# Performance work log

Measured on AMD Instinct MI355X. Metric: run time of the kernel, lower is better.

## Reference

```python
import math
import jax
import jax.numpy as jnp
from jax import lax
import numpy as np

D_MODEL = 1024
BATCH = 8
SEQ = 4096
DEPTH = 2

CTX_LEN = 256
GRID_W = 64
ROPE_BASE = 10000.0
F32 = jnp.float32
NEG_INF = -1e30
LN_EPS = 1e-6

HY_W = 256
HY_ORDER = 2
HY_DIRS = 2
HY_EMB = 33
HY_FFN = 64
HY_MIN_DECAY = math.log(1e-2) / 1.5
HY_MAX_DECAY = math.log(1e-2) / 0.3

SWA_HEADS = 4
SWA_KV = 2
SWA_HD = 64
SWA_WIN = 128
SWA_BLOCK = 128

RW_HEADS = 4
RW_HD = 64
RW_W = RW_HEADS * RW_HD
RW_DECAY_R = 64
RW_AAA_R = 64
RW_GATE_R = 128
RW_GN_EPS = 64e-5

DF_HEADS = 4
DF_HD = 32
DF_VD = 2 * DF_HD
DF_W = DF_HEADS * DF_VD
DF_BLOCK = 128

N_BRANCH = 4
BR_W = 256
D_FF = 2816
DN_ALPHA = (2 * DEPTH) ** 0.25
DN_BETA = (8 * DEPTH) ** -0.25

SWA_SIZES = (SWA_HEADS * SWA_HD, SWA_KV * SWA_HD, SWA_KV * SWA_HD)
RW_SIZES = (RW_W, RW_W, RW_W, RW_DECAY_R, RW_DECAY_R, RW_AAA_R, RW_GATE_R, RW_GATE_R)
DF_SIZES = (DF_W, DF_W, DF_W)
IN_SIZES = (3 * HY_W, sum(SWA_SIZES), sum(RW_SIZES), sum(DF_SIZES), N_BRANCH * D_MODEL)
IN_COLS = sum(IN_SIZES)


def split_at(t, sizes):
    return jnp.split(t, np.cumsum(sizes)[:-1].tolist(), axis=-1)


def layer_norm(x, g=None, b=None):
    xf = x.astype(F32)
    mu = jnp.mean(xf, -1, keepdims=True)
    var = jnp.mean(jnp.square(xf - mu), -1, keepdims=True)
    y = (xf - mu) * lax.rsqrt(var + LN_EPS)
    if g is not None:
        y = y * g + b
    return y.astype(x.dtype)


def modulate(x, shift, scale):
    return layer_norm(x) * (1 + scale) + shift


def dwconv3(x, w, b):
    xp = jnp.pad(x, ((0, 0), (1, 1), (0, 0)))
    return xp[:, :-2] * w[0] + x * w[1] + xp[:, 2:] * w[2] + b


def axial_rope(x):
    L, d = x.shape[1], x.shape[-1]
    rows = L // GRID_W
    row = jnp.repeat(jnp.arange(rows), GRID_W)
    col = jnp.tile(jnp.arange(GRID_W), rows)
    nf = d // 4
    inv = ROPE_BASE ** (-jnp.arange(nf, dtype=F32) / nf)
    bshape = (L,) + (1,) * (x.ndim - 3) + (nf,)
    xf = x.astype(F32)
    out = []
    for half, pos in enumerate((row, col)):
        ang = (pos.astype(F32)[:, None] * inv[None, :]).reshape(bshape)
        cos, sin = jnp.cos(ang), jnp.sin(ang)
        xh = xf[..., half * 2 * nf:(half + 1) * 2 * nf]
        x1, x2 = xh[..., :nf], xh[..., nf:]
        out += [x1 * cos - x2 * sin, x1 * sin + x2 * cos]
    return jnp.concatenate(out, -1).astype(x.dtype)


def sink_softmax(logit_list, sink_b):
    lead = logit_list[0].shape[:-1]
    z = jnp.concatenate([t.astype(F32) for t in logit_list]
                        + [jnp.broadcast_to(sink_b.astype(F32), lead + (1,))], -1)
    return jax.nn.softmax(z, -1)[..., :-1]


def hyena_spectrum(L, w1, b1, w2, b2, w3, freq):
    t = jnp.linspace(0.0, 1.0, L, dtype=F32)[:, None]
    bands = (HY_EMB - 1) // 2
    w = 2.0 * math.pi * jnp.arange(L, dtype=F32) / L
    fb = jnp.linspace(1e-4, bands - 1, bands, dtype=F32)
    ang = w[:, None] * fb[None, :]
    z = jnp.concatenate([t, jnp.cos(ang), -jnp.sin(ang)], -1)
    fr = freq.astype(F32)
    hdn = jnp.sin(fr * (z @ w1.astype(F32) + b1.astype(F32)))
    hdn = jnp.sin(fr * (hdn @ w2.astype(F32) + b2.astype(F32)))
    filt = (hdn @ w3.astype(F32)).reshape(L, HY_ORDER, HY_DIRS, HY_W)
    deltas = jnp.abs(jnp.linspace(HY_MIN_DECAY, HY_MAX_DECAY, HY_W, dtype=F32))
    filt = filt * jnp.exp(-t * deltas[None, :])[:, None, None, :]
    filt = filt / jnp.sum(jnp.abs(filt), axis=(0, 2), keepdims=True)
    fwd, bwd = filt[:, :, 0], filt[:, :, 1]
    kern = jnp.concatenate([fwd, jnp.zeros_like(fwd[:1]), bwd[:0:-1]], axis=0)
    return jnp.fft.rfft(kern, axis=0)


def fft_longconv(z, kf, bias):
    L = z.shape[1]
    zf = jnp.fft.rfft(z.astype(F32), n=2 * L, axis=1)
    y = jnp.fft.irfft(zf * kf[None], n=2 * L, axis=1)[:, :L]
    return (y + z * bias).astype(z.dtype)


def hyena_mix(p, conv_w, conv_b, kf, bias):
    v, x1, x2 = jnp.split(dwconv3(p, conv_w, conv_b), 3, -1)
    zz = x1 * fft_longconv(v, kf[:, 0], bias[0])
    return x2 * fft_longconv(zz, kf[:, 1], bias[1])


def hyena_branch(p, pc, need_ctx, conv_w, conv_b, fw1, fb1, fw2, fb2, fw3, ffreq, bias):
    kf = hyena_spectrum(p.shape[1], fw1, fb1, fw2, fb2, fw3, ffreq)
    y = hyena_mix(p, conv_w, conv_b, kf, bias)
    yc = None
    if need_ctx:
        kfc = hyena_spectrum(pc.shape[1], fw1, fb1, fw2, fb2, fw3, ffreq)
        yc = hyena_mix(pc, conv_w, conv_b, kfc, bias)
    return y, yc


def swa_latent(q, k, v, kc, vc, sink):
    B, L = q.shape[:2]
    nb = L // SWA_BLOCK
    G = SWA_HEADS // SWA_KV
    scale = SWA_HD ** -0.5
    qb = q.reshape(B, nb, SWA_BLOCK, SWA_KV, G, SWA_HD)

    def band(t):
        tp = jnp.pad(t, ((0, 0), (SWA_BLOCK, SWA_BLOCK), (0, 0), (0, 0)))
        tp = tp.reshape(B, nb + 2, SWA_BLOCK, SWA_KV, SWA_HD)
        return jnp.concatenate([tp[:, :-2], tp[:, 1:-1], tp[:, 2:]], axis=2)

    kb, vb = band(k), band(v)
    s_loc = jnp.einsum('bnqkgd,bnskd->bnkgqs', qb, kb).astype(F32) * scale
    s_ctx = jnp.einsum('bnqkgd,bckd->bnkgqc', qb, kc).astype(F32) * scale
    blk = jnp.arange(nb)[:, None, None]
    qpos = blk * SWA_BLOCK + jnp.arange(SWA_BLOCK)[None, :, None]
    kpos = (blk - 1) * SWA_BLOCK + jnp.arange(3 * SWA_BLOCK)[None, None, :]
    valid = (jnp.abs(kpos - qpos) <= SWA_WIN) & (kpos >= 0) & (kpos < L)
    s_loc = jnp.where(valid[None, :, None, None], s_loc, NEG_INF)
    p = sink_softmax([s_loc, s_ctx], sink.reshape(SWA_KV, G)[:, :, None, None])
    nl = 3 * SWA_BLOCK
    o = (jnp.einsum('bnkgqs,bnskd->bnqkgd', p[..., :nl].astype(v.dtype), vb)
         + jnp.einsum('bnkgqc,bckd->bnqkgd', p[..., nl:].astype(v.dtype), vc))
    return o.reshape(B, L, SWA_HEADS * SWA_HD)


def swa_context(qc, kc, vc, sink):
    B, C = qc.shape[:2]
    G = SWA_HEADS // SWA_KV
    qg = qc.reshape(B, C, SWA_KV, G, SWA_HD)
    s = jnp.einsum('bqkgd,bckd->bkgqc', qg, kc).astype(F32) * SWA_HD ** -0.5
    p = sink_softmax([s], sink.reshape(SWA_KV, G)[:, :, None, None])
    o = jnp.einsum('bkgqc,bckd->bqkgd', p.astype(vc.dtype), vc)
    return o.reshape(B, C, SWA_HEADS * SWA_HD)


def swa_branch(p, pc, need_ctx, sink):
    B, L = p.shape[:2]
    C = pc.shape[1]
    q, k, v = split_at(p, SWA_SIZES)
    qc, kc, vc = split_at(pc, SWA_SIZES)
    q = axial_rope(q.reshape(B, L, SWA_HEADS, SWA_HD))
    k = axial_rope(k.reshape(B, L, SWA_KV, SWA_HD))
    v = v.reshape(B, L, SWA_KV, SWA_HD)
    kc = kc.reshape(B, C, SWA_KV, SWA_HD)
    vc = vc.reshape(B, C, SWA_KV, SWA_HD)
    y = swa_latent(q, k, v, kc, vc, sink)
    yc = swa_context(qc.reshape(B, C, SWA_HEADS, SWA_HD), kc, vc, sink) if need_ctx else None
    return y, yc


def rwkv_streams(p, mu, w0, w2, a0, a2, g2, k_k, k_a):
    B, L = p.shape[:2]
    pp = jnp.pad(p, ((0, 0), (1, 1), (0, 0)))
    p = p + (0.5 * (pp[:, :-2] + pp[:, 2:]) - p) * mu
    r, k, v, wd_f, wd_b, ad, gd_f, gd_b = split_at(p, RW_SIZES)

    def heads(t):
        return t.reshape(B, L, RW_HEADS, RW_HD)

    def decay(wd, w0d, w2d):
        wlog = -jax.nn.softplus(-(w0d + jnp.tanh(wd) @ w2d)) - 0.5
        return jnp.exp(-jnp.exp(wlog.astype(F32)))

    a = jax.nn.sigmoid(a0 + ad @ a2)
    kk = heads(k * k_k).astype(F32)
    kk = kk / jnp.maximum(jnp.sqrt(jnp.sum(kk * kk, -1, keepdims=True)), 1e-12)
    k = k * (1 + (a - 1) * k_a)
    g_f = jax.nn.sigmoid(gd_f) @ g2[0]
    g_b = jax.nn.sigmoid(gd_b) @ g2[1]
    return (heads(r), heads(k), heads(v), kk, heads(a),
            heads(decay(wd_f, w0[0], w2[0])), heads(decay(wd_b, w0[1], w2[1])),
            heads(g_f), heads(g_b))


def rwkv_scan(state0, r, dec, k, v, kk, a, reverse, emit):
    xs = tuple(jnp.moveaxis(t.astype(F32), 1, 0) for t in (r, dec, k, v, kk, a))

    def step(S, inp):
        r_t, w_t, k_t, v_t, kk_t, a_t = inp
        sa = jnp.einsum('bhvk,bhk->bhv', S, -kk_t)
        S = (S * w_t[:, :, None, :] + sa[..., None] * (kk_t * a_t)[:, :, None, :]
             + v_t[..., None] * k_t[:, :, None, :])
        return S, (jnp.einsum('bhvk,bhk->bhv', S, r_t) if emit else None)

    S, out = lax.scan(step, state0, xs, reverse=reverse)
    return S, (jnp.moveaxis(out, 0, 1) if emit else None)


def rwkv_out(o_f, o_b, r, k, v, g_f, g_b, r_k, lnx_g, lnx_b):
    B, L = r.shape[:2]
    gam = lnx_g.reshape(RW_HEADS, RW_HD)
    bet = lnx_b.reshape(RW_HEADS, RW_HD)

    def gn(o):
        mu = jnp.mean(o, -1, keepdims=True)
        var = jnp.mean(jnp.square(o - mu), -1, keepdims=True)
        return (o - mu) * lax.rsqrt(var + RW_GN_EPS) * gam + bet

    bonus = jnp.sum(r * k * r_k, -1, keepdims=True) * v
    y = (gn(o_f) + bonus) * g_f + (gn(o_b) + bonus) * g_b
    return y.reshape(B, L, RW_W).astype(v.dtype)


def rwkv_branch(p, pc, need_ctx, mu, w0, w2, a0, a2, g2, k_k, k_a, r_k, lnx_g, lnx_b):
    r, k, v, kk, a, d_f, d_b, g_f, g_b = rwkv_streams(p, mu, w0, w2, a0, a2, g2, k_k, k_a)
    rc, kc, vc, kkc, ac, dc_f, dc_b, gc_f, gc_b = rwkv_streams(pc, mu, w0, w2, a0, a2, g2, k_k, k_a)
    S0 = jnp.zeros((p.shape[0], RW_HEADS, RW_HD, RW_HD), F32)
    Sf, oc_f = rwkv_scan(S0, rc, dc_f, kc, vc, kkc, ac, False, need_ctx)
    Sb, oc_b = rwkv_scan(S0, rc, dc_b, kc, vc, kkc, ac, True, need_ctx)
    _, o_f = rwkv_scan(Sf, r, d_f, k, v, kk, a, False, True)
# ... rest of the reference not shown
```

## Files before the change

kernel.hip:

```cpp
#include <hip/hip_runtime.h>
#include <hip/hip_cooperative_groups.h>
#include <cstdio>
#include <cstdint>
namespace cg = cooperative_groups;

#define DI __device__ __forceinline__
typedef unsigned short bf16_t;
typedef short bf16x8 __attribute__((ext_vector_type(8)));
typedef float f32x4 __attribute__((ext_vector_type(4)));

constexpr int D = 1024, NB = 8, SL = 4096, CL = 256;
constexpr int ML = NB * SL, MC = NB * CL, MT = ML + MC;
constexpr int KEYS = SL + CL;
constexpr int NTHR = 512;
constexpr float DN_ALPHA = 1.41421356237f;
constexpr size_t UNIT = (size_t)MT * 512;

constexpr size_t WB_IN = 0;
constexpr size_t WB_GATE = WB_IN + (size_t)3328 * 1024 * 2;
constexpr size_t WB_BR = WB_GATE + (size_t)4096 * 1024 * 2;
constexpr size_t WB_OUT = WB_BR + (size_t)4 * 1024 * 256 * 2;
constexpr size_t WB_UP = WB_OUT + (size_t)1024 * 1024 * 2;
constexpr size_t WB_DOWN = WB_UP + (size_t)5632 * 1024 * 2;
constexpr size_t WB_END = WB_DOWN + (size_t)1024 * 2816 * 2;
constexpr size_t OFF_KF = WB_END;
constexpr size_t OFF_HC = OFF_KF + (size_t)512 * 8192 * 8;
constexpr size_t OFF_MISC = OFF_HC + (size_t)MC * D * 4;
constexpr size_t MISC_MOD = OFF_MISC;
constexpr size_t MISC_TW = MISC_MOD + (size_t)2 * 9 * 6144 * 4;
constexpr size_t MISC_RAWC = MISC_TW + 4096 * 8;
constexpr size_t MISC_GCTX = MISC_RAWC + (size_t)256 * 1024 * 4;
constexpr size_t MISC_RWW = MISC_GCTX + (size_t)512 * 512 * 4;
constexpr size_t RWW_F = MISC_RWW, RWW_B = RWW_F + 256 * 64 * 2, RWW_A = RWW_B + 256 * 64 * 2, RWW_GF = RWW_A + 256 * 64 * 2, RWW_GB = RWW_GF + 256 * 128 * 2;
constexpr size_t OFF_R = OFF_MISC + (size_t)4 * 1024 * 1024;
constexpr size_t MISC_BAR = OFF_R - 256;
static_assert(RWW_GB + 256 * 128 * 2 <= MISC_BAR, "misc overflow");
constexpr size_t R_YHY = OFF_R, R_YSW = OFF_R + UNIT, R_YDF = OFF_R + 2 * UNIT;
constexpr size_t R_PHY = OFF_R + 3 * UNIT;
constexpr size_t R_PSW = OFF_R + 6 * UNIT;
constexpr size_t R_VTSW = R_PSW + (size_t)MT * 384 * 2;
constexpr size_t R_PDF = OFF_R + 8 * UNIT;
constexpr size_t R_VTDF = OFF_R + 10 * UNIT;
constexpr size_t R_PRW = OFF_R + 11 * UNIT;
constexpr size_t R_STR = R_PRW + (size_t)MT * 1216 * 2;
constexpr size_t R_G = R_STR + 7 * UNIT;
constexpr size_t R_END = R_G + 2 * UNIT;
constexpr size_t R_RAWF = OFF_R;
constexpr size_t R_OF = R_PHY, R_OB = R_PHY + UNIT;
constexpr size_t R_URE = R_PSW;
constexpr size_t R_YRW = R_VTDF;
constexpr size_t R_ACC = R_PRW;
constexpr size_t R_U = R_STR;
constexpr size_t R_HID = OFF_R;
static_assert(R_END <= (size_t)512 * 1024 * 1024, "ws overflow");
static_assert((size_t)MT * 2816 * 2 <= 11 * UNIT, "hid");

constexpr int SMEM_BYTES = 136 * 1024;

struct Params {
  const float* in[43];
  float* out;
  char* ws;
};

DI int my_tid() { int t = (int)__builtin_amdgcn_workitem_id_x(); asm volatile("" : "+v"(t)); return t; }
DI unsigned f2bf(float f) { unsigned u = __float_as_uint(f); u += 0x7fffu + ((u >> 16) & 1u); return u >> 16; }
DI float bf2f(unsigned h) { return __uint_as_float(h << 16); }
typedef __bf16 bf16v2_t __attribute__((ext_vector_type(2)));
typedef float f32v2_t __attribute__((ext_vector_type(2)));
DI unsigned pack2(float lo, float hi) { f32v2_t v = {lo, hi}; bf16v2_t b = __builtin_convertvector(v, bf16v2_t); return __builtin_bit_cast(unsigned, b); }

DI float bflo(unsigned w) { return __uint_as_float(w << 16); }
DI float bfhi(unsigned w) { return __uint_as_float(w & 0xffff0000u); }
DI float sigmoidf_(float x) { return 1.f / (1.f + __expf(-x)); }
DI float siluf_(float x) { return x / (1.f + __expf(-x)); }
DI float wave_sum(float v) {
#pragma unroll
  for (int o = 32; o >= 1; o >>= 1) v += __shfl_xor(v, o);
  return v;
}
template <int CTRL> DI float dpp_mov(float v) {
  return __int_as_float(__builtin_amdgcn_update_dpp(0, __float_as_int(v), CTRL, 0xf, 0xf, false));
}
DI float sum16(float v) {
  v += dpp_mov<0xB1>(v);
  v += dpp_mov<0x4E>(v);
  v += dpp_mov<0x141>(v);
  v += dpp_mov<0x140>(v);
  return v;
}
// ... 86 lines not shown
#pragma unroll
      for (int i = 0; i < 6; ++i) { __builtin_amdgcn_sched_group_barrier(0x200, 1, 0); __builtin_amdgcn_sched_group_barrier(0x020, 1, 0); __builtin_amdgcn_sched_group_barrier(0x008, 2, 0); }
      __builtin_amdgcn_sched_barrier(0);
      lds_barrier();
      READF(fa0, fb0, 1, 0);
      READF(fa1, fb1, 1, 1);
      MMA(fa0, fb0);
#pragma unroll
      for (int i = 0; i < 4 + NTW; ++i) { __builtin_amdgcn_sched_group_barrier(0x100, 1, 0); __builtin_amdgcn_sched_group_barrier(0x008, 2, 0); }
      __builtin_amdgcn_sched_barrier(0);
      if (kt + 2 < nk) SSTORE(R1, 0);
      if (kt + 4 < nk) GLOAD(R1, (kt + 4) * 64);
      MMA(fa1, fb1);
#pragma unroll
      for (int i = 0; i < 6; ++i) { __builtin_amdgcn_sched_group_barrier(0x200, 1, 0); __builtin_amdgcn_sched_group_barrier(0x020, 1, 0); __builtin_amdgcn_sched_group_barrier(0x008, 2, 0); }
      __builtin_amdgcn_sched_barrier(0);
      lds_barrier();
      if (kt + 2 < nk) READF(fa0, fb0, 0, 0);
    }
  } else {
    lds_barrier();
    for (int kt = 0; kt < nk; ++kt) {
      const int st = kt & 1;
      if (kt + 1 < nk) GLOAD(R0, (kt + 1) * 64);
      __builtin_amdgcn_sched_barrier(0);
      COMPUTE(st);
      __builtin_amdgcn_sched_barrier(0);
      if (kt + 1 < nk) SSTORE(R0, st ^ 1);
      lds_barrier();
    }
  }
}

DI bool next_tile(int i, int MTILES, int NTILES, int& mt, int& nt) {
  const int xcd = blockIdx.x & 7, slot = blockIdx.x >> 3, nslot = gridDim.x >> 3;
  const int m_lo = (MTILES * xcd) >> 3, m_hi = (MTILES * (xcd + 1)) >> 3, Mloc = m_hi - m_lo;
  const int q = i * nslot + slot;
  if (q >= Mloc * NTILES) return false;
  const int gidx = q / (4 * NTILES), m0 = gidx * 4;
  const int rows = (Mloc - m0) < 4 ? (Mloc - m0) : 4;
  const int within = q - gidx * 4 * NTILES;
  nt = within / rows; mt = m_lo + m0 + within % rows;
  return true;
}

struct RowPlain { long base; DI long operator()(int r) const { return base + r; } };
struct RowHalo { long rowbase; int t0; int len; DI long operator()(int r) const { int t = t0 + r; return (t >= 0 && t < len) ? rowbase + t : -1; } };

template <int NTW> DI void zero_acc(f32x4 (&acc)[4][NTW]) {
#pragma unroll
  for (int i = 0; i < 4; ++i)
#pragma unroll
    for (int j = 0; j < NTW; ++j) acc[i][j] = (f32x4){0.f, 0.f, 0.f, 0.f};
}

DI void cvt_unit(const float* __restrict__ src, int ldsrc, int srccol0, int k0, bf16_t* __restrict__ dst, int K, int n0, char* smem, bool perm = true) {
  float* T = (float*)smem;
  const int tid = my_tid();
  __syncthreads();
  if (srccol0 >= 0) {
#pragma unroll
    for (int i = 0; i < 8; ++i) {
      int idx = tid + i * 512; int k = idx >> 6, n = idx & 63;
      T[k * 65 + n] = src[(long)(k0 + k) * ldsrc + srccol0 + n];
    }
  }
  __syncthreads();
  int nd = tid >> 3, kc = (tid & 7) * 8; int n = perm ? ((nd & 15) * 4 + (nd >> 4)) : nd;
  uint4 o = make_uint4(0, 0, 0, 0);
  if (srccol0 >= 0) {
    o.x = pack2(T[(kc + 0) * 65 + n], T[(kc + 1) * 65 + n]);
    o.y = pack2(T[(kc + 2) * 65 + n], T[(kc + 3) * 65 + n]);
    o.z = pack2(T[(kc + 4) * 65 + n], T[(kc + 5) * 65 + n]);
    o.w = pack2(T[(kc + 6) * 65 + n], T[(kc + 7) * 65 + n]);
  }
  *(uint4*)(dst + (long)(n0 + nd) * K + k0 + kc) = o;
}

DI void ph_convert(const Params& p, int l, char* smem) {
  for (int u = blockIdx.x; u < 4508; u += gridDim.x) {
    if (u < 832) {
      int gI = u >> 4, kt = u & 15; int n0 = gI * 64; int sc;
      if (n0 < 1280) sc = n0; else if (n0 < 2048) sc = 2496 + (n0 - 1280); else if (n0 < 3264) sc = 1280 + (n0 - 2048); else sc = -1;
      cvt_unit(p.in[6] + (size_t)l * 1024 * 7360, 7360, sc, kt * 64, (bf16_t*)(p.ws + WB_IN), 1024, n0, smem);
    } else if (u < 1856) {
      int v = u - 832; int gI = v >> 4, kt = v & 15;
      cvt_unit(p.in[6] + (size_t)l * 1024 * 7360, 7360, 3264 + gI * 64, kt * 64, (bf16_t*)(p.ws + WB_GATE), 1024, gI * 64, smem);
    } else if (u < 2112) {
      int v = u - 1856; int gI = v >> 2, kt = v & 3; int j = gI >> 4, gg = gI & 15;
      cvt_unit(p.in[33] + ((size_t)l * 4 + j) * 256 * 1024, 1024, gg * 64, kt * 64, (bf16_t*)(p.ws + WB_BR) + (size_t)j * 1024 * 256, 256, gg * 64, smem);
    } else if (u < 2368) {
      int v = u - 2112; int gI = v >> 4, kt = v & 15;
      cvt_unit(p.in[34] + (size_t)l * 1024 * 1024, 1024, gI * 64, kt * 64, (bf16_t*)(p.ws + WB_OUT), 1024, gI * 64, smem);
    } else if (u < 3776) {
      int v = u - 2368; int gI = v >> 4, kt = v & 15; int nt = gI >> 1, hb = gI & 1;
      cvt_unit(p.in[37] + (size_t)l * 1024 * 5632, 5632, hb * 2816 + nt * 64, kt * 64, (bf16_t*)(p.ws + WB_UP), 1024, gI * 64, smem);
    } else if (u < 4480) {
      int v = u - 3776; int gI = v / 44, kt = v % 44;
      cvt_unit(p.in[40] + (size_t)l * 2816 * 1024, 1024, gI * 64, kt * 64, (bf16_t*)(p.ws + WB_DOWN), 2816, gI * 64, smem);
    } else {
      int v = u - 4480;
      if (v < 4) cvt_unit(p.in[19] + (size_t)l * 2 * 64 * 256, 256, v * 64, 0, (bf16_t*)(p.ws + RWW_F), 64, v * 64, smem, false);
      else if (v < 8) cvt_unit(p.in[19] + (size_t)l * 2 * 64 * 256 + 64 * 256, 256, (v - 4) * 64, 0, (bf16_t*)(p.ws + RWW_B), 64, (v - 4) * 64, smem, false);
      else if (v < 12) cvt_unit(p.in[21] + (size_t)l * 64 * 256, 256, (v - 8) * 64, 0, (bf16_t*)(p.ws + RWW_A), 64, (v - 8) * 64, smem, false);
      else if (v < 20) { int w = v - 12; cvt_unit(p.in[22] + (size_t)l * 2 * 128 * 256, 256, (w >> 1) * 64, (w & 1) * 64, (bf16_t*)(p.ws + RWW_GF), 128, (w >> 1) * 64, smem, false); }
      else { int w = v - 20; cvt_unit(p.in[22] + (size_t)l * 2 * 128 * 256 + 128 * 256, 256, (w >> 1) * 64, (w & 1) * 64, (bf16_t*)(p.ws + RWW_GB), 128, (w >> 1) * 64, smem, false); }
    }
  }
}

DI void ph_ada(const Params& p, char* smem) {
  float* S = (float*)smem;
  float* R = S + 9 * 1024;
  const int tid = my_tid();
  bool loaded = false;
  for (int u = blockIdx.x; u < 192; u += gridDim.x) {
    if (!loaded) {
      __syncthreads();
      for (int i = tid; i < 9 * 1024; i += NTHR) { float c = i < 8192 ? p.in[1][i] : p.in[3][i - 8192]; S[i] = siluf_(c); }
      loaded = true;
    }
    __syncthreads();
    int l = u / 96, n0 = (u % 96) * 64;
    int col = tid & 63, ks = tid >> 6;
    const float* W = p.in[4] + (size_t)l * 1024 * 6144 + n0 + col;
    float a[9];
#pragma unroll
    for (int b = 0; b < 9; ++b) a[b] = 0.f;
    for (int k = ks * 128; k < ks * 128 + 128; ++k) {
// ... 220 lines not shown
      for (int i = 0; i < 4; ++i) {
        float4 gg = *(const float4*)(ag + i * 256 + lane * 4), bb = *(const float4*)(ab + i * 256 + lane * 4);
        v[i].x = v[i].x * gg.x + bb.x; v[i].y = v[i].y * gg.y + bb.y; v[i].z = v[i].z * gg.z + bb.z; v[i].w = v[i].w * gg.w + bb.w;
        *(float4*)(dst + i * 256 + lane * 4) = v[i];
      }
      if (U) {
        s = 0.f;
#pragma unroll
        for (int i = 0; i < 4; ++i) s += v[i].x + v[i].y + v[i].z + v[i].w;
        mu = wave_sum(s) * (1.f / 1024.f); q = 0.f;
#pragma unroll
        for (int i = 0; i < 4; ++i) { v[i].x -= mu; v[i].y -= mu; v[i].z -= mu; v[i].w -= mu; q += v[i].x * v[i].x + v[i].y * v[i].y + v[i].z * v[i].z + v[i].w * v[i].w; }
        rs = rsqrtf(wave_sum(q) * (1.f / 1024.f) + 1e-6f);
#pragma unroll
        for (int i = 0; i < 4; ++i) { v[i].x *= rs; v[i].y *= rs; v[i].z *= rs; v[i].w *= rs; }
      }
    }
    if (U) {
      const float* m = mod + (size_t)mod_idx(row) * 6144 + sh_off;
#pragma unroll
      for (int i = 0; i < 4; ++i) {
        float4 sh = *(const float4*)(m + i * 256 + lane * 4), sc = *(const float4*)(m + 1024 + i * 256 + lane * 4);
        uint2 o; o.x = pack2(v[i].x * (1.f + sc.x) + sh.x, v[i].y * (1.f + sc.y) + sh.y);
        o.y = pack2(v[i].z * (1.f + sc.z) + sh.z, v[i].w * (1.f + sc.w) + sh.w);
        *(uint2*)(U + (size_t)row * D + i * 256 + lane * 4) = o;
      }
    }
  }
}

DI void ph_inproj(const Params& p, char* smem) {
  const bf16_t* U = (const bf16_t*)(p.ws + R_U);
  const bf16_t* Bt = (const bf16_t*)(p.ws + WB_IN);
  const int lane = my_tid() & 63, wid = my_tid() >> 6, wm = wid >> 1, wn = wid & 1, g = lane >> 4, r16 = lane & 15;
  for (int it = 0;; ++it) {
    int mtile, ntile;
    if (!next_tile(it, 136, 26, mtile, ntile)) break;
    f32x4 acc[4][4]; zero_acc<4>(acc);
    gemm_main<4, true>(acc, U, 1024, RowPlain{(long)mtile * 256}, Bt + (size_t)ntile * 128 * 1024, 1024, 1024, smem);
    int b, key0;
    if (mtile < 128) { b = mtile >> 4; key0 = (mtile & 15) * 256; } else { b = mtile - 128; key0 = SL; }
    bf16_t* tbase = nullptr; int tcols = 0, tcol0 = 0;
    if (ntile < 6) { tbase = (bf16_t*)(p.ws + R_PHY); tcols = 768; tcol0 = ntile * 128; }
    else if (ntile == 9) { tbase = (bf16_t*)(p.ws + R_VTSW); tcols = 128; tcol0 = 0; }
    else if (ntile == 14 || ntile == 15) { tbase = (bf16_t*)(p.ws + R_VTDF); tcols = 256; tcol0 = (ntile - 14) * 128; }
    if (tbase) {
#pragma unroll
      for (int mt = 0; mt < 4; ++mt)
#pragma unroll
        for (int nt = 0; nt < 4; ++nt) {
          int col = tcol0 + wn * 64 + r16 * 4 + nt;
          int key = key0 + wm * 64 + mt * 16 + g * 4;
          uint2 o; o.x = pack2(acc[mt][nt][0], acc[mt][nt][1]); o.y = pack2(acc[mt][nt][2], acc[mt][nt][3]);
          *(uint2*)(tbase + ((size_t)b * tcols + col) * KEYS + key) = o;
        }
    } else {
      bf16_t* rb; int ld, c0, cmax;
      if (ntile < 9) { rb = (bf16_t*)(p.ws + R_PSW); ld = 384; c0 = (ntile - 6) * 128; cmax = 384; }
      else if (ntile < 14) { rb = (bf16_t*)(p.ws + R_PDF); ld = 512; c0 = (ntile - 10) * 128; cmax = 512; }
      else { rb = (bf16_t*)(p.ws + R_PRW); ld = 1216; c0 = (ntile - 16) * 128; cmax = 1216; }
      const int col = c0 + wn * 64 + r16 * 4;
      if (col < cmax) {
#pragma unroll
        for (int mt = 0; mt < 4; ++mt)
#pragma unroll
          for (int j = 0; j < 4; ++j) {
            size_t row = (size_t)mtile * 256 + wm * 64 + mt * 16 + g * 4 + j;
            uint2 o; o.x = pack2(acc[mt][0][j], acc[mt][1][j]); o.y = pack2(acc[mt][2][j], acc[mt][3][j]);
            *(uint2*)(rb + row * ld + col) = o;
          }
      }
    }
  }
}

DI float hy_conv3(const bf16_t* __restrict__ P, int t, int len, float w0, float w1, float w2, float bias) {
  float a = t >= 1 ? bf2f(P[t - 1]) : 0.f, b = bf2f(P[t]), c = (t + 1 < len) ? bf2f(P[t + 1]) : 0.f;
  return w0 * a + w1 * b + w2 * c + bias;
}
DI void ph_hyena(const Params& p, int l, char* smem) {
  float2* X = (float2*)smem; float2* W = X + 8192;
  const int tid = my_tid();
  const bf16_t* PT = (const bf16_t*)(p.ws + R_PHY);
  const float2* kf = (const float2*)(p.ws + OFF_KF);
  const float* cw = p.in[7] + (size_t)l * 3 * 768; const float* cb = p.in[8] + (size_t)l * 768;
  const float* hb = p.in[15] + (size_t)l * 512;
  bf16_t* Y = (bf16_t*)(p.ws + R_YHY);
  bool tw = false;
  for (int u = blockIdx.x; u < 1024; u += gridDim.x) {
    if (!tw) { load_twiddles(p, W); tw = true; }
    const int bp = u >> 8, c = u & 255; const int b0 = bp * 2, b1 = b0 + 1;
    const bf16_t* P0 = PT + ((size_t)b0 * 768) * KEYS; const bf16_t* P1 = PT + ((size_t)b1 * 768) * KEYS;
    float wv0 = cw[c], wv1 = cw[768 + c], wv2 = cw[1536 + c], bv = cb[c];
    float wa0 = cw[256 + c], wa1 = cw[768 + 256 + c], wa2 = cw[1536 + 256 + c], ba = cb[256 + c];
    float wb0 = cw[512 + c], wb1 = cw[768 + 512 + c], wb2 = cw[1536 + 512 + c], bb = cb[512 + c];
    const float bias0 = hb[c], bias1 = hb[256 + c];
    float2 vv[8];
    __syncthreads();
#pragma unroll
    for (int i = 0; i < 8; ++i) {
      int t = tid + i * 512;
      vv[i].x = hy_conv3(P0 + (size_t)c * KEYS, t, SL, wv0, wv1, wv2, bv);
      vv[i].y = hy_conv3(P1 + (size_t)c * KEYS, t, SL, wv0, wv1, wv2, bv);
      X[t] = vv[i]; X[t + 4096] = make_float2(0.f, 0.f);
// ... 583 lines not shown
          float v0 = bflo(accS[mt][nt].x) + sigmoidf_(accG[mt][nt][0]) * bflo(pb[mt][nt].x);
          float v1 = bfhi(accS[mt][nt].x) + sigmoidf_(accG[mt][nt][1]) * bfhi(pb[mt][nt].x);
          float v2 = bflo(accS[mt][nt].y) + sigmoidf_(accG[mt][nt][2]) * bflo(pb[mt][nt].y);
          float v3 = bfhi(accS[mt][nt].y) + sigmoidf_(accG[mt][nt][3]) * bfhi(pb[mt][nt].y);
          accS[mt][nt].x = pack2(v0, v1); accS[mt][nt].y = pack2(v2, v3);
        }
    }
#pragma unroll
    for (int mt = 0; mt < 4; ++mt) {
      const int col = ntile * 128 + wn * 64 + r16 * 4;
      const size_t row = (size_t)mtile * 256 + wm * 64 + mt * 16 + g * 4;
      uint2 o;
      o.x = (accS[mt][0].x & 0xffffu) | (accS[mt][1].x << 16); o.y = (accS[mt][2].x & 0xffffu) | (accS[mt][3].x << 16);
      *(uint2*)(ACC + (row + 0) * 1024 + col) = o;
      o.x = (accS[mt][0].x >> 16) | (accS[mt][1].x & 0xffff0000u); o.y = (accS[mt][2].x >> 16) | (accS[mt][3].x & 0xffff0000u);
      *(uint2*)(ACC + (row + 1) * 1024 + col) = o;
      o.x = (accS[mt][0].y & 0xffffu) | (accS[mt][1].y << 16); o.y = (accS[mt][2].y & 0xffffu) | (accS[mt][3].y << 16);
      *(uint2*)(ACC + (row + 2) * 1024 + col) = o;
      o.x = (accS[mt][0].y >> 16) | (accS[mt][1].y & 0xffff0000u); o.y = (accS[mt][2].y >> 16) | (accS[mt][3].y & 0xffff0000u);
      *(uint2*)(ACC + (row + 3) * 1024 + col) = o;
    }
  }
}

DI void ph_resgemm(const Params& p, int l, const bf16_t* A, int K, const bf16_t* Bt, const float* hsrc_lat, const float* hsrc_ctx, int gate_off, char* smem) {
  const int lane = my_tid() & 63, wid = my_tid() >> 6, wm = wid >> 1, wn = wid & 1, g = lane >> 4, r16 = lane & 15;
  const int mtiles = (l == 0) ? 136 : 128;
  const float* mod = (const float*)(p.ws + MISC_MOD) + (size_t)l * 9 * 6144;
  float* hc = (float*)(p.ws + OFF_HC);
  for (int it = 0;; ++it) {
    int mtile, ntile;
    if (!next_tile(it, mtiles, 8, mtile, ntile)) break;
    f32x4 acc[4][4]; zero_acc<4>(acc);
    gemm_main<4, true>(acc, A, K, RowPlain{(long)mtile * 256}, Bt + (size_t)ntile * 128 * K, K, K, smem);
    const int b = mtile < 128 ? (mtile >> 4) : 8;
    const float* gt = mod + (size_t)b * 6144 + gate_off;
    const int col = ntile * 128 + wn * 64 + r16 * 4;
    const float4 gv = *(const float4*)(gt + col);
#pragma unroll
    for (int mt = 0; mt < 4; ++mt)
#pragma unroll
      for (int e = 0; e < 4; ++e) {
        const int row = mtile * 256 + wm * 64 + mt * 16 + g * 4 + e;
        const float* hs; float* hd;
        if (row < ML) { size_t o = (size_t)row * D + col; hs = hsrc_lat + o; hd = p.out + o; }
        else { size_t o = (size_t)(row - ML) * D + col; hs = hsrc_ctx + o; hd = hc + o; }
        const float4 h = *(const float4*)hs;
        float4 r;
        r.x = DN_ALPHA * h.x + gv.x * acc[mt][0][e]; r.y = DN_ALPHA * h.y + gv.y * acc[mt][1][e];
        r.z = DN_ALPHA * h.z + gv.z * acc[mt][2][e]; r.w = DN_ALPHA * h.w + gv.w * acc[mt][3][e];
        *(float4*)hd = r;
      }
  }
}

DI void ph_ffnup(const Params& p, int l, char* smem) {
  const bf16_t* U = (const bf16_t*)(p.ws + R_U);
  const bf16_t* Bt = (const bf16_t*)(p.ws + WB_UP);
  bf16_t* HID = (bf16_t*)(p.ws + R_HID);
  const float* cw = p.in[38] + (size_t)l * 3 * 5632; const float* cb = p.in[39] + (size_t)l * 5632;
  const int tid = my_tid(), lane = tid & 63, wid = tid >> 6, wm = wid >> 1, wn = wid & 1, g = lane >> 4, r16 = lane & 15;
  const int mtiles = (l == 0) ? 152 : 136;
  float* T = (float*)smem;
  for (int it = 0;; ++it) {
    int mtile, ntile;
    if (!next_tile(it, mtiles, 44, mtile, ntile)) break;
    long rowbase; int tt, len;
    if (mtile < 136) { int b = mtile / 17; tt = mtile % 17; len = SL; rowbase = (long)b * SL; }
    else { int v = mtile - 136; int b = v >> 1; tt = v & 1; len = CL; rowbase = (long)ML + b * CL; }
    f32x4 acc[4][4]; zero_acc<4>(acc);
    gemm_main<4, true>(acc, U, 1024, RowHalo{rowbase, tt * 254 - 1, len}, Bt + (size_t)ntile * 128 * 1024, 1024, 1024, smem);
#pragma unroll
    for (int mt = 0; mt < 4; ++mt)
#pragma unroll
      for (int e = 0; e < 4; ++e)
        *(float4*)(T + (wm * 64 + mt * 16 + g * 4 + e) * 132 + wn * 64 + r16 * 4) = make_float4(acc[mt][0][e], acc[mt][1][e], acc[mt][2][e], acc[mt][3][e]);
    __syncthreads();
    {
      const int ch = tid & 63, rgp = tid >> 6; const int ca = ntile * 64 + ch, cbx = 2816 + ca;
      const float a0 = cw[ca], a1 = cw[5632 + ca], a2 = cw[2 * 5632 + ca], ab = cb[ca];
      const float b0 = cw[cbx], b1 = cw[5632 + cbx], b2 = cw[2 * 5632 + cbx], bb = cb[cbx];
      for (int r = 1 + rgp; r <= 254; r += 8) {
        int tok = tt * 254 - 1 + r;
        if (tok < len) {
          float av = a0 * T[(r - 1) * 132 + ch] + a1 * T[r * 132 + ch] + a2 * T[(r + 1) * 132 + ch] + ab;
          float bv = b0 * T[(r - 1) * 132 + 64 + ch] + b1 * T[r * 132 + 64 + ch] + b2 * T[(r + 1) * 132 + 64 + ch] + bb;
          HID[(size_t)(rowbase + tok) * 2816 + ca] = (bf16_t)f2bf(siluf_(av) * bv);
        }
      }
    }
  }
}

#ifndef REP_PREP
#define REP_PREP 1
#endif
#ifndef REP_GEMM
#define REP_GEMM 1
#endif
#ifndef REP_HY
#define REP_HY 1
#endif
#ifndef REP_RWP
#define REP_RWP 1
#endif
#ifndef REP_SCAN
#define REP_SCAN 1
#endif
#ifndef REP_ATTN
#define REP_ATTN 1
#endif
#ifndef PH_END
#define PH_END 24
#endif
DI void grid_barrier(unsigned* bar, unsigned& epoch) {
  __syncthreads();
  epoch += 1;
  if (my_tid() == 0) {
    __threadfence();
// ... 34 lines not shown
  SYNC_OR_RET(B0 + 3);
  for (int rep = 0; rep < REP_SCAN; ++rep) ph_scan(p, smem);
  for (int rep = 0; rep < REP_ATTN; ++rep) ph_attn(p, l, smem);
  SYNC_OR_RET(B0 + 4);
  ph_rwout(p, l);
  ph_ln(hl_src, hc_src, nullptr, nullptr, nullptr, nullptr, (bf16_t*)(p.ws + R_URE), mod, 0, l == 0 ? MT : ML);
  SYNC_OR_RET(B0 + 5);
  for (int rep = 0; rep < REP_GEMM; ++rep) ph_merge(p, l, smem);
  SYNC_OR_RET(B0 + 6);
  ph_resgemm(p, l, (const bf16_t*)(p.ws + R_ACC), 1024, (const bf16_t*)(p.ws + WB_OUT), hl_src, hc_src, 2048, smem);
  if (l == 0) hy_rawfilter(p, 1, SL, (float*)(p.ws + R_RAWF), smem);
  SYNC_OR_RET(B0 + 7);
  ph_ln(p.out, hc, p.out, hc, p.in[35] + (size_t)l * D, p.in[36] + (size_t)l * D, (bf16_t*)(p.ws + R_U), mod, 3072, l == 0 ? MT : ML);
  if (l == 0) ph_kf(p, 1, smem);
  SYNC_OR_RET(B0 + 8);
  for (int rep = 0; rep < REP_GEMM; ++rep) ph_ffnup(p, l, smem);
  SYNC_OR_RET(B0 + 9);
  ph_resgemm(p, l, (const bf16_t*)(p.ws + R_HID), 2816, (const bf16_t*)(p.ws + WB_DOWN), p.out, hc, 5120, smem);
  SYNC_OR_RET(B0 + 10);
  if (l == 0) {
    ph_ln(p.out, hc, p.out, hc, p.in[41], p.in[42], (bf16_t*)(p.ws + R_U), mod + 9 * 6144, 0, MT);
    ph_convert(p, 1, smem);
  } else {
    ph_ln(p.out, hc, p.out, hc, p.in[41] + (size_t)l * D, p.in[42] + (size_t)l * D, nullptr, mod, 0, ML);
  }
  SYNC_OR_RET(B0 + 11);
}

__global__ void __launch_bounds__(NTHR) mega(Params p) {
  extern __shared__ __attribute__((aligned(16))) char smem[];
  cg::grid_group grid = cg::this_grid();
  unsigned epoch = 0;
  if (blockIdx.x == 0 && my_tid() == 0) *(unsigned*)(p.ws + MISC_BAR) = 0u;
  run_layer<0>(p, grid, smem, epoch);
  if (PH_END > 12) run_layer<1>(p, grid, smem, epoch);
}

extern "C" void kernel_launch(void* const* d_in, const int* in_sizes, int n_in, void* d_out, int out_size,
                              void* d_ws, size_t ws_size, hipStream_t stream) {
  static int grid_blocks = 0;
  if (!grid_blocks) {
    int dev = 0, cus = 0, per_cu = 0;
    (void)hipGetDevice(&dev);
    (void)hipDeviceGetAttribute(&cus, hipDeviceAttributeMultiprocessorCount, dev);
    (void)hipFuncSetAttribute((const void*)mega, hipFuncAttributeMaxDynamicSharedMemorySize, SMEM_BYTES);
    (void)hipOccupancyMaxActiveBlocksPerMultiprocessor(&per_cu, mega, NTHR, SMEM_BYTES);
    if (per_cu < 1) per_cu = 1;
    if (per_cu > 1) per_cu = 1;
    grid_blocks = cus * per_cu;
  }
  Params p{};
  for (int i = 0; i < 43; ++i) p.in[i] = (const float*)d_in[i];
  p.out = (float*)d_out; p.ws = (char*)d_ws;
  void* args[] = {&p};
  hipError_t e = hipLaunchCooperativeKernel((void*)mega, dim3(grid_blocks), dim3(NTHR), args, SMEM_BYTES, stream);
  if (e != hipSuccess) fprintf(stderr, "cooperative launch failed: %s (grid %d)\n", hipGetErrorString(e), grid_blocks);
}
```

Baseline: 8.358 ms.

## Use direct-to-LDS loads and 256x256 tiles for input and FFN-up GEMMs

```diff
diff --git a/kernel.hip b/kernel.hip
--- a/kernel.hip
+++ b/kernel.hip
@@ -34,7 +34,8 @@
 constexpr size_t RWW_F = MISC_RWW, RWW_B = RWW_F + 256 * 64 * 2, RWW_A = RWW_B + 256 * 64 * 2, RWW_GF = RWW_A + 256 * 64 * 2, RWW_GB = RWW_GF + 256 * 128 * 2;
 constexpr size_t OFF_R = OFF_MISC + (size_t)4 * 1024 * 1024;
 constexpr size_t MISC_BAR = OFF_R - 256;
-static_assert(RWW_GB + 256 * 128 * 2 <= MISC_BAR, "misc overflow");
+constexpr size_t MISC_ZERO = OFF_R - 512;
+static_assert(RWW_GB + 256 * 128 * 2 <= MISC_ZERO, "misc overflow");
 constexpr size_t R_YHY = OFF_R, R_YSW = OFF_R + UNIT, R_YDF = OFF_R + 2 * UNIT;
 constexpr size_t R_PHY = OFF_R + 3 * UNIT;
 constexpr size_t R_PSW = OFF_R + 6 * UNIT;
@@ -55,7 +56,7 @@
 static_assert(R_END <= (size_t)512 * 1024 * 1024, "ws overflow");
 static_assert((size_t)MT * 2816 * 2 <= 11 * UNIT, "hid");
 
-constexpr int SMEM_BYTES = 136 * 1024;
+constexpr int SMEM_BYTES = 144 * 1024;
 
 struct Params {
   const float* in[43];
@@ -208,6 +209,120 @@
   }
 }
 
+#define GLDS16(gp, lp) __builtin_amdgcn_global_load_lds((const unsigned*)(gp), (unsigned*)(lp), 16, 0, 0)
+template <class RowFn>
+DI void gemm_glds(f32x4 (&acc)[4][4], const bf16_t* __restrict__ A, int lda, RowFn rowfn,
+                  const bf16_t* __restrict__ Bt, int ldb, int K, char* smem, const bf16_t* zrow) {
+  constexpr int A_BYTES = 256 * 128, STAGE = A_BYTES + 128 * 128;
+  const int tid = my_tid(), lane = tid & 63, wid = tid >> 6, wm = wid >> 1, wn = wid & 1, g = lane >> 4, r16 = lane & 15;
+  const int lrow = tid >> 3, c = (tid & 7) ^ (lrow & 7);
+  const long a0 = rowfn(lrow), a1 = rowfn(lrow + 64), a2 = rowfn(lrow + 128), a3 = rowfn(lrow + 192);
+  const bf16_t* pa0 = (a0 >= 0 ? A + a0 * lda : zrow) + c * 8; const int m0 = a0 >= 0 ? 1 : 0;
+  const bf16_t* pa1 = (a1 >= 0 ? A + a1 * lda : zrow) + c * 8; const int m1 = a1 >= 0 ? 1 : 0;
+  const bf16_t* pa2 = (a2 >= 0 ? A + a2 * lda : zrow) + c * 8; const int m2 = a2 >= 0 ? 1 : 0;
+  const bf16_t* pa3 = (a3 >= 0 ? A + a3 * lda : zrow) + c * 8; const int m3 = a3 >= 0 ? 1 : 0;
+  const bf16_t* pb0 = Bt + (long)lrow * ldb + c * 8; const bf16_t* pb1 = pb0 + (long)64 * ldb;
+  auto ISSUE = [&](int kt, int bi) {
+    char* d = smem + bi * STAGE + tid * 16;
+    const int k0 = kt * 64;
+    GLDS16(pa0 + k0 * m0, d); GLDS16(pa1 + k0 * m1, d + 8192); GLDS16(pa2 + k0 * m2, d + 16384); GLDS16(pa3 + k0 * m3, d + 24576);
+    GLDS16(pb0 + k0, d + A_BYTES); GLDS16(pb1 + k0, d + A_BYTES + 8192);
+  };
+  auto COMPUTE = [&](int bi) {
+    const char* As = smem + bi * STAGE + (wm * 64 + r16) * 128;
+    const char* Bs = smem + bi * STAGE + A_BYTES + (wn * 64 + r16) * 128;
+#pragma unroll
+    for (int kk = 0; kk < 2; ++kk) {
+      const int sw = ((kk * 4 + g) ^ (r16 & 7)) << 4;
+      bf16x8 af[4], bfr[4];
+#pragma unroll
+      for (int mt = 0; mt < 4; ++mt) af[mt] = *(const bf16x8*)(As + mt * 16 * 128 + sw);
+#pragma unroll
+      for (int nt = 0; nt < 4; ++nt) bfr[nt] = *(const bf16x8*)(Bs + nt * 16 * 128 + sw);
+#pragma unroll
+      for (int mt = 0; mt < 4; ++mt)
+#pragma unroll
+        for (int nt = 0; nt < 4; ++nt)
+          acc[mt][nt] = __builtin_amdgcn_mfma_f32_16x16x32_bf16(af[mt], bfr[nt], acc[mt][nt], 0, 0, 0);
+    }
+  };
+  const int nk = K >> 6;
+  __syncthreads();
+  ISSUE(0, 0);
+  ISSUE(1, 1);
+  asm volatile("s_waitcnt vmcnt(6)" ::: "memory");
+  __builtin_amdgcn_s_barrier();
+  asm volatile("" ::: "memory");
+  int bi = 0;
+  for (int kt = 0; kt < nk; ++kt) {
+    const int b2 = bi >= 1 ? bi - 1 : 2;
+    if (kt + 2 < nk) ISSUE(kt + 2, b2);
+    COMPUTE(bi);
+    if (kt + 2 < nk) asm volatile("s_waitcnt vmcnt(6)" ::: "memory");
+    else asm volatile("s_waitcnt vmcnt(0)" ::: "memory");
+    asm volatile("s_waitcnt lgkmcnt(0)" ::: "memory");
+    __builtin_amdgcn_s_barrier();
+    asm volatile("" ::: "memory");
+    bi = bi == 2 ? 0 : bi + 1;
+  }
+}
+
+DI void gemm_glds256(f32x4 (&acc)[8][4], const bf16_t* __restrict__ A, int lda, long arow0,
+                     const bf16_t* __restrict__ Bt, int ldb, int K, char* smem) {
+  constexpr int A_BYTES = 256 * 128, STAGE = 2 * A_BYTES;
+  const int tid = my_tid(), lane = tid & 63, wid = tid >> 6, wm = wid >> 2, wn = wid & 3, g = lane >> 4, r16 = lane & 15;
+  const int lrow = tid >> 3, c = (tid & 7) ^ (lrow & 7);
+  const bf16_t* pa = A + (arow0 + lrow) * (long)lda + c * 8;
+  const bf16_t* pb = Bt + (long)lrow * ldb + c * 8;
+  const long a64 = (long)64 * lda, b64 = (long)64 * ldb;
+  auto ISSUE = [&](int kt, int bi) {
+    char* d = smem + bi * STAGE + tid * 16;
+    const int k0 = kt * 64;
+    GLDS16(pa + k0, d); GLDS16(pa + a64 + k0, d + 8192); GLDS16(pa + 2 * a64 + k0, d + 16384); GLDS16(pa + 3 * a64 + k0, d + 24576);
+    GLDS16(pb + k0, d + A_BYTES); GLDS16(pb + b64 + k0, d + A_BYTES + 8192); GLDS16(pb + 2 * b64 + k0, d + A_BYTES + 16384); GLDS16(pb + 3 * b64 + k0, d + A_BYTES + 24576);
+  };
+  auto COMPUTE = [&](int bi) {
+    const char* As = smem + bi * STAGE + (wm * 128 + r16) * 128;
+    const char* Bs = smem + bi * STAGE + A_BYTES + (wn * 64 + r16) * 128;
+#pragma unroll
+    for (int kk = 0; kk < 2; ++kk) {
+      const int sw = ((kk * 4 + g) ^ (r16 & 7)) << 4;
+      bf16x8 bfr[4];
+#pragma unroll
+      for (int nt = 0; nt < 4; ++nt) bfr[nt] = *(const bf16x8*)(Bs + nt * 16 * 128 + sw);
+#pragma unroll
+      for (int mt = 0; mt < 8; ++mt) {
+        const bf16x8 af = *(const bf16x8*)(As + mt * 16 * 128 + sw);
+#pragma unroll
+        for (int nt = 0; nt < 4; ++nt)
+          acc[mt][nt] = __builtin_amdgcn_mfma_f32_16x16x32_bf16(af, bfr[nt], acc[mt][nt], 0, 0, 0);
+      }
+    }
+  };
+  const int nk = K >> 6;
+  __syncthreads();
+  ISSUE(0, 0);
+  asm volatile("s_waitcnt vmcnt(0)" ::: "memory");
+  __builtin_amdgcn_s_barrier();
+  asm volatile("" ::: "memory");
+  int bi = 0;
+  for (int kt = 0; kt < nk; ++kt) {
+    if (kt + 1 < nk) ISSUE(kt + 1, bi ^ 1);
+    COMPUTE(bi);
+    asm volatile("s_waitcnt vmcnt(0)" ::: "memory");
+    asm volatile("s_waitcnt lgkmcnt(0)" ::: "memory");
+    __builtin_amdgcn_s_barrier();
+    asm volatile("" ::: "memory");
+    bi ^= 1;
+  }
+}
+DI void zero_acc256(f32x4 (&acc)[8][4]) {
+#pragma unroll
+  for (int i = 0; i < 8; ++i)
+#pragma unroll
+    for (int j = 0; j < 4; ++j) acc[i][j] = (f32x4){0.f, 0.f, 0.f, 0.f};
+}
+
 DI bool next_tile(int i, int MTILES, int NTILES, int& mt, int& nt) {
   const int xcd = blockIdx.x & 7, slot = blockIdx.x >> 3, nslot = gridDim.x >> 3;
   const int m_lo = (MTILES * xcd) >> 3, m_hi = (MTILES * (xcd + 1)) >> 3, Mloc = m_hi - m_lo;
@@ -269,8 +384,8 @@
       int v = u - 2112; int gI = v >> 4, kt = v & 15;
       cvt_unit(p.in[34] + (size_t)l * 1024 * 1024, 1024, gI * 64, kt * 64, (bf16_t*)(p.ws + WB_OUT), 1024, gI * 64, smem);
     } else if (u < 3776) {
-      int v = u - 2368; int gI = v >> 4, kt = v & 15; int nt = gI >> 1, hb = gI & 1;
-      cvt_unit(p.in[37] + (size_t)l * 1024 * 5632, 5632, hb * 2816 + nt * 64, kt * 64, (bf16_t*)(p.ws + WB_UP), 1024, gI * 64, smem);
+      int v = u - 2368; int gI = v >> 4, kt = v & 15; int nt = gI >> 2, q = gI & 3;
+      cvt_unit(p.in[37] + (size_t)l * 1024 * 5632, 5632, (q >> 1) * 2816 + nt * 128 + (q & 1) * 64, kt * 64, (bf16_t*)(p.ws + WB_UP), 1024, gI * 64, smem);
     } else if (u < 4480) {
       int v = u - 3776; int gI = v / 44, kt = v % 44;
       cvt_unit(p.in[40] + (size_t)l * 2816 * 1024, 1024, gI * 64, kt * 64, (bf16_t*)(p.ws + WB_DOWN), 2816, gI * 64, smem);
@@ -557,44 +672,43 @@
 DI void ph_inproj(const Params& p, char* smem) {
   const bf16_t* U = (const bf16_t*)(p.ws + R_U);
   const bf16_t* Bt = (const bf16_t*)(p.ws + WB_IN);
-  const int lane = my_tid() & 63, wid = my_tid() >> 6, wm = wid >> 1, wn = wid & 1, g = lane >> 4, r16 = lane & 15;
+  const int lane = my_tid() & 63, wid = my_tid() >> 6, wm = wid >> 2, wn = wid & 3, g = lane >> 4, r16 = lane & 15;
   for (int it = 0;; ++it) {
     int mtile, ntile;
-    if (!next_tile(it, 136, 26, mtile, ntile)) break;
-    f32x4 acc[4][4]; zero_acc<4>(acc);
-    gemm_main<4, true>(acc, U, 1024, RowPlain{(long)mtile * 256}, Bt + (size_t)ntile * 128 * 1024, 1024, 1024, smem);
+    if (!next_tile(it, 136, 13, mtile, ntile)) break;
+    f32x4 acc[8][4]; zero_acc256(acc);
+    gemm_glds256(acc, U, 1024, (long)mtile * 256, Bt + (size_t)ntile * 256 * 1024, 1024, 1024, smem);
     int b, key0;
     if (mtile < 128) { b = mtile >> 4; key0 = (mtile & 15) * 256; } else { b = mtile - 128; key0 = SL; }
+    const int wc0 = ntile * 256 + wn * 64;
     bf16_t* tbase = nullptr; int tcols = 0, tcol0 = 0;
-    if (ntile < 6) { tbase = (bf16_t*)(p.ws + R_PHY); tcols = 768; tcol0 = ntile * 128; }
-    else if (ntile == 9) { tbase = (bf16_t*)(p.ws + R_VTSW); tcols = 128; tcol0 = 0; }
-    else if (ntile == 14 || ntile == 15) { tbase = (bf16_t*)(p.ws + R_VTDF); tcols = 256; tcol0 = (ntile - 14) * 128; }
+    if (wc0 < 768) { tbase = (bf16_t*)(p.ws + R_PHY); tcols = 768; tcol0 = wc0; }
+    else if (wc0 >= 1152 && wc0 < 1280) { tbase = (bf16_t*)(p.ws + R_VTSW); tcols = 128; tcol0 = wc0 - 1152; }
+    else if (wc0 >= 1792 && wc0 < 2048) { tbase = (bf16_t*)(p.ws + R_VTDF); tcols = 256; tcol0 = wc0 - 1792; }
     if (tbase) {
 #pragma unroll
-      for (int mt = 0; mt < 4; ++mt)
+      for (int mt = 0; mt < 8; ++mt)
 #pragma unroll
         for (int nt = 0; nt < 4; ++nt) {
-          int col = tcol0 + wn * 64 + r16 * 4 + nt;
-          int key = key0 + wm * 64 + mt * 16 + g * 4;
+          int col = tcol0 + r16 * 4 + nt;
+          int key = key0 + wm * 128 + mt * 16 + g * 4;
           uint2 o; o.x = pack2(acc[mt][nt][0], acc[mt][nt][1]); o.y = pack2(acc[mt][nt][2], acc[mt][nt][3]);
           *(uint2*)(tbase + ((size_t)b * tcols + col) * KEYS + key) = o;
         }
-    } else {
-      bf16_t* rb; int ld, c0, cmax;
-      if (ntile < 9) { rb = (bf16_t*)(p.ws + R_PSW); ld = 384; c0 = (ntile - 6) * 128; cmax = 384; }
-      else if (ntile < 14) { rb = (bf16_t*)(p.ws + R_PDF); ld = 512; c0 = (ntile - 10) * 128; cmax = 512; }
-      else { rb = (bf16_t*)(p.ws + R_PRW); ld = 1216; c0 = (ntile - 16) * 128; cmax = 1216; }
-      const int col = c0 + wn * 64 + r16 * 4;
-      if (col < cmax) {
-#pragma unroll
-        for (int mt = 0; mt < 4; ++mt)
-#pragma unroll
-          for (int j = 0; j < 4; ++j) {
-            size_t row = (size_t)mtile * 256 + wm * 64 + mt * 16 + g * 4 + j;
-            uint2 o; o.x = pack2(acc[mt][0][j], acc[mt][1][j]); o.y = pack2(acc[mt][2][j], acc[mt][3][j]);
-            *(uint2*)(rb + row * ld + col) = o;
-          }
-      }
+    } else if (wc0 < 3264) {
+      bf16_t* rb; int ld, c0;
+      if (wc0 < 1152) { rb = (bf16_t*)(p.ws + R_PSW); ld = 384; c0 = wc0 - 768; }
+      else if (wc0 < 1792) { rb = (bf16_t*)(p.ws + R_PDF); ld = 512; c0 = wc0 - 1280; }
+      else { rb = (bf16_t*)(p.ws + R_PRW); ld = 1216; c0 = wc0 - 2048; }
+      const int col = c0 + r16 * 4;
+#pragma unroll
+      for (int mt = 0; mt < 8; ++mt)
+#pragma unroll
+        for (int j = 0; j < 4; ++j) {
+          size_t row = (size_t)mtile * 256 + wm * 128 + mt * 16 + g * 4 + j;
+          uint2 o; o.x = pack2(acc[mt][0][j], acc[mt][1][j]); o.y = pack2(acc[mt][2][j], acc[mt][3][j]);
+          *(uint2*)(rb + row * ld + col) = o;
+        }
     }
   }
 }
@@ -1244,7 +1358,7 @@
     int mtile, ntile;
     if (!next_tile(it, mtiles, 8, mtile, ntile)) break;
     f32x4 acc[4][4]; zero_acc<4>(acc);
-    gemm_main<4, true>(acc, A, K, RowPlain{(long)mtile * 256}, Bt + (size_t)ntile * 128 * K, K, K, smem);
+    gemm_glds(acc, A, K, RowPlain{(long)mtile * 256}, Bt + (size_t)ntile * 128 * K, K, K, smem, (const bf16_t*)(p.ws + MISC_ZERO));
     const int b = mtile < 128 ? (mtile >> 4) : 8;
     const float* gt = mod + (size_t)b * 6144 + gate_off;
     const int col = ntile * 128 + wn * 64 + r16 * 4;
@@ -1271,32 +1385,37 @@
   const bf16_t* Bt = (const bf16_t*)(p.ws + WB_UP);
   bf16_t* HID = (bf16_t*)(p.ws + R_HID);
   const float* cw = p.in[38] + (size_t)l * 3 * 5632; const float* cb = p.in[39] + (size_t)l * 5632;
-  const int tid = my_tid(), lane = tid & 63, wid = tid >> 6, wm = wid >> 1, wn = wid & 1, g = lane >> 4, r16 = lane & 15;
+  const int tid = my_tid(), lane = tid & 63, wid = tid >> 6, wm = wid >> 2, wn = wid & 3, g = lane >> 4, r16 = lane & 15;
   const int mtiles = (l == 0) ? 152 : 136;
-  float* T = (float*)smem;
+  constexpr int TS = 528;
   for (int it = 0;; ++it) {
     int mtile, ntile;
-    if (!next_tile(it, mtiles, 44, mtile, ntile)) break;
+    if (!next_tile(it, mtiles, 22, mtile, ntile)) break;
     long rowbase; int tt, len;
     if (mtile < 136) { int b = mtile / 17; tt = mtile % 17; len = SL; rowbase = (long)b * SL; }
     else { int v = mtile - 136; int b = v >> 1; tt = v & 1; len = CL; rowbase = (long)ML + b * CL; }
-    f32x4 acc[4][4]; zero_acc<4>(acc);
-    gemm_main<4, true>(acc, U, 1024, RowHalo{rowbase, tt * 254 - 1, len}, Bt + (size_t)ntile * 128 * 1024, 1024, 1024, smem);
-#pragma unroll
-    for (int mt = 0; mt < 4; ++mt)
-#pragma unroll
-      for (int e = 0; e < 4; ++e)
-        *(float4*)(T + (wm * 64 + mt * 16 + g * 4 + e) * 132 + wn * 64 + r16 * 4) = make_float4(acc[mt][0][e], acc[mt][1][e], acc[mt][2][e], acc[mt][3][e]);
+    f32x4 acc[8][4]; zero_acc256(acc);
+    gemm_glds256(acc, U, 1024, rowbase + tt * 254 - 1, Bt + (size_t)ntile * 256 * 1024, 1024, 1024, smem);
+#pragma unroll
+    for (int mt = 0; mt < 8; ++mt)
+#pragma unroll
+      for (int e = 0; e < 4; ++e) {
+        uint2 o; o.x = pack2(acc[mt][0][e], acc[mt][1][e]); o.y = pack2(acc[mt][2][e], acc[mt][3][e]);
+        *(uint2*)(smem + (wm * 128 + mt * 16 + g * 4 + e) * TS + (wn * 64 + r16 * 4) * 2) = o;
+      }
     __syncthreads();
     {
-      const int ch = tid & 63, rgp = tid >> 6; const int ca = ntile * 64 + ch, cbx = 2816 + ca;
+      const int ch = tid & 127, rgp = tid >> 7; const int ca = ntile * 128 + ch, cbx = 2816 + ca;
       const float a0 = cw[ca], a1 = cw[5632 + ca], a2 = cw[2 * 5632 + ca], ab = cb[ca];
       const float b0 = cw[cbx], b1 = cw[5632 + cbx], b2 = cw[2 * 5632 + cbx], bb = cb[cbx];
-      for (int r = 1 + rgp; r <= 254; r += 8) {
-        int tok = tt * 254 - 1 + r;
+      for (int r = 1 + rgp; r <= 254; r += 4) {
+        const int tok = tt * 254 - 1 + r;
         if (tok < len) {
-          float av = a0 * T[(r - 1) * 132 + ch] + a1 * T[r * 132 + ch] + a2 * T[(r + 1) * 132 + ch] + ab;
-          float bv = b0 * T[(r - 1) * 132 + 64 + ch] + b1 * T[r * 132 + 64 + ch] + b2 * T[(r + 1) * 132 + 64 + ch] + bb;
+          const char* Tr = smem + r * TS + ch * 2;
+          const float pa = tok >= 1 ? bf2f(*(const bf16_t*)(Tr - TS)) : 0.f, pb_ = tok >= 1 ? bf2f(*(const bf16_t*)(Tr - TS + 256)) : 0.f;
+          const float na = tok + 1 < len ? bf2f(*(const bf16_t*)(Tr + TS)) : 0.f, nb = tok + 1 < len ? bf2f(*(const bf16_t*)(Tr + TS + 256)) : 0.f;
+          const float av = a0 * pa + a1 * bf2f(*(const bf16_t*)(Tr)) + a2 * na + ab;
+          const float bv = b0 * pb_ + b1 * bf2f(*(const bf16_t*)(Tr + 256)) + b2 * nb + bb;
           HID[(size_t)(rowbase + tok) * 2816 + ca] = (bf16_t)f2bf(siluf_(av) * bv);
         }
       }
@@ -1397,6 +1516,7 @@
   cg::grid_group grid = cg::this_grid();
   unsigned epoch = 0;
   if (blockIdx.x == 0 && my_tid() == 0) *(unsigned*)(p.ws + MISC_BAR) = 0u;
+  if (blockIdx.x == 0 && my_tid() < 64) *(unsigned*)(p.ws + MISC_ZERO + my_tid() * 4) = 0u;
   run_layer<0>(p, grid, smem, epoch);
   if (PH_END > 12) run_layer<1>(p, grid, smem, epoch);
 }
```

New measurement: 8.278 ms. Within noise of the previous version (-1.0%).
